# Performance work log

Hardware: AMD Instinct MI355X
Metric: run time of the kernel (lower is better)

The kernel has to match this reference:

```python
import math
import jax, jax.numpy as jnp
from jax import lax
import numpy as np

D_MODEL = 2048
BATCH = 4
SEQ = 2048
DEPTH = 4

RET_HEADS = 4
RET_DIM = 128
FOX_HEADS = 4
FOX_DIM = 128
DSA_HEADS = 4
DSA_DIM = 128
DSA_Q_RANK = 512
IDX_HEADS = 16
IDX_DIM = 64
DSA_TOPK = 256
SSD_HEADS = 16
SSD_HEAD_DIM = 64
SSD_GROUPS = 2
SSD_STATE = 128
SSD_CONV = 4
SSD_INNER = SSD_HEADS * SSD_HEAD_DIM
SSD_XBC = SSD_INNER + 2 * SSD_GROUPS * SSD_STATE
D_FF = 4 * D_MODEL
N_BUCKETS = 32
MAX_DISTANCE = 128
Q_BLOCK = 128
CHUNK = 128
EPS = 1e-6
N_BRANCH = 4
BRANCH_WIDTHS = (RET_HEADS * RET_DIM, FOX_HEADS * FOX_DIM, DSA_HEADS * DSA_DIM, SSD_INNER)
IN_SIZES = (
    RET_HEADS * RET_DIM, RET_HEADS * RET_DIM, RET_HEADS * RET_DIM, RET_HEADS * RET_DIM,
    FOX_HEADS * FOX_DIM, FOX_HEADS * FOX_DIM, FOX_HEADS * FOX_DIM, FOX_HEADS,
    DSA_Q_RANK, DSA_DIM, DSA_DIM, IDX_DIM, IDX_HEADS,
    SSD_INNER, SSD_XBC, SSD_HEADS,
    N_BRANCH * D_MODEL,
)
IN_TOTAL = sum(IN_SIZES)


def rms_norm(x, g):
    xf = x.astype(jnp.float32)
    y = xf * lax.rsqrt(jnp.mean(xf * xf, axis=-1, keepdims=True) + EPS)
    return (y * g.astype(jnp.float32)).astype(x.dtype)


def split_axis(t, sizes, axis):
    return jnp.split(t, np.cumsum(sizes)[:-1].tolist(), axis=axis)


def heads(t, n):
    return t.reshape(t.shape[0], t.shape[1], n, -1)


def rotary(x, pos):
    half = x.shape[-1] // 2
    inv = 1.0 / (10000.0 ** (jnp.arange(half, dtype=jnp.float32) / half))
    ang = pos.astype(jnp.float32)[:, None] * inv[None, :]
    cos, sin = jnp.cos(ang)[:, None, :], jnp.sin(ang)[:, None, :]
    x1, x2 = x[..., :half], x[..., half:]
    return jnp.concatenate([x1 * cos - x2 * sin, x1 * sin + x2 * cos], axis=-1)


def t5_bucket(dist):
    max_exact = N_BUCKETS // 2
    d = jnp.maximum(dist, 0)
    log_ratio = jnp.log(jnp.maximum(d, 1).astype(jnp.float32) / max_exact) / math.log(MAX_DISTANCE / max_exact)
    large = jnp.minimum(max_exact + (log_ratio * (N_BUCKETS - max_exact)).astype(jnp.int32), N_BUCKETS - 1)
    return jnp.where(d < max_exact, d, large)


def retention(q, k, v, g):
    B, S, H, Dh = q.shape
    n = S // CHUNK
    pos = jnp.arange(S)
    q = rotary(q.astype(jnp.float32), pos)
    k = rotary(k.astype(jnp.float32), pos) * (Dh ** -0.5)
    v = v.astype(jnp.float32)
    log_gamma = jnp.log1p(-jnp.exp2(-5.0 - jnp.arange(H, dtype=jnp.float32)))
    qc = q.reshape(B, n, CHUNK, H, Dh)
    kc = k.reshape(B, n, CHUNK, H, Dh)
    vc = v.reshape(B, n, CHUNK, H, Dh)
    i = jnp.arange(CHUNK, dtype=jnp.float32)
    rel = i[:, None] - i[None, :]
    decay = jnp.where(rel >= 0, jnp.exp(log_gamma[:, None, None] * jnp.maximum(rel, 0.0)), 0.0)
    scores = jnp.einsum('bnihd,bnjhd->bnhij', qc, kc) * decay
    y_inner = jnp.einsum('bnhij,bnjhd->bnihd', scores, vc)
    k_dec = jnp.exp(log_gamma[None, :] * (CHUNK - 1.0 - i)[:, None])
    q_dec = jnp.exp(log_gamma[None, :] * (i + 1.0)[:, None])
    chunk_kv = jnp.einsum('bnjhd,jh,bnjhe->bnhde', kc, k_dec, vc)
    chunk_decay = jnp.exp(log_gamma * CHUNK)[None, :, None, None]

    def step(state, kv):
        return chunk_decay * state + kv, state

    _, prev = lax.scan(step, jnp.zeros((B, H, Dh, Dh), jnp.float32), jnp.moveaxis(chunk_kv, 1, 0))
    prev = jnp.moveaxis(prev, 0, 1)
    y_cross = jnp.einsum('bnihd,ih,bnhde->bnihe', qc, q_dec, prev)
    y = (y_inner + y_cross).reshape(B, S, H, Dh)
    yc = y - jnp.mean(y, axis=-1, keepdims=True)
    y = yc * lax.rsqrt(jnp.mean(yc * yc, axis=-1, keepdims=True) + EPS)
    out = jax.nn.silu(g.astype(jnp.float32)) * y
    return out.reshape(B, S, H * Dh)


def forgetting_attention(q, k, v, f_logit, qn_g, kn_g):
    B, S, H, Dh = q.shape
    nb = S // Q_BLOCK
    q = rms_norm(q.astype(jnp.float32), qn_g) * (Dh ** -0.5)
    k = rms_norm(k.astype(jnp.float32), kn_g)
    v = v.astype(jnp.float32)
    F = jnp.cumsum(jax.nn.log_sigmoid(f_logit.astype(jnp.float32)), axis=1)
    FT = F.transpose(0, 2, 1)
    qb = q.reshape(B, nb, Q_BLOCK, H, Dh).transpose(1, 0, 2, 3, 4)
    Fb = F.reshape(B, nb, Q_BLOCK, H).transpose(1, 0, 3, 2)
    tb = jnp.arange(S).reshape(nb, Q_BLOCK)
    s_idx = jnp.arange(S)

    def block(args):
        qi, Fi, ti = args
        logits = jnp.einsum('bqhd,bshd->bhqs', qi, k) + (Fi[..., None] - FT[:, :, None, :])
        logits = jnp.where((s_idx[None, :] <= ti[:, None])[None, None], logits, -jnp.inf)
        p = jax.nn.softmax(logits, axis=-1)
        return jnp.einsum('bhqs,bshd->bqhd', p, v)

    out = lax.map(block, (qb, Fb, tb))
    return out.transpose(1, 0, 2, 3, 4).reshape(B, S, H * Dh)


def sparse_attention(c_q, k, v, idx_k, idx_w, cq_g, w_uq, w_qidx, qn_g, kn_g, rel_bias):
    B, S, _ = c_q.shape
    nb = S // Q_BLOCK
    topk = min(DSA_TOPK, S // 4)
    cq = rms_norm(c_q, cq_g)
    q = rms_norm((cq @ w_uq).reshape(B, S, DSA_HEADS, DSA_DIM).astype(jnp.float32), qn_g) * (DSA_DIM ** -0.5)
    q_idx = (cq @ w_qidx).reshape(B, S, IDX_HEADS, IDX_DIM).astype(jnp.float32) * (IDX_DIM ** -0.5)
    w_h = idx_w.astype(jnp.float32) * (IDX_HEADS ** -0.5)
    k_idx = idx_k.astype(jnp.float32)
    k = rms_norm(k.astype(jnp.float32), kn_g)
    v = v.astype(jnp.float32)
    bias_table = rel_bias.astype(jnp.float32)
    qb = q.reshape(B, nb, Q_BLOCK, DSA_HEADS, DSA_DIM).transpose(1, 0, 2, 3, 4)
    qib = q_idx.reshape(B, nb, Q_BLOCK, IDX_HEADS, IDX_DIM).transpose(1, 0, 2, 3, 4)
    wb = w_h.reshape(B, nb, Q_BLOCK, IDX_HEADS).transpose(1, 0, 2, 3)
    tb = jnp.arange(S).reshape(nb, Q_BLOCK)
    s_idx = jnp.arange(S)
    gather = jax.vmap(lambda kb, sb: kb[sb])

    def block(args):
        qi, qidx_i, wi, ti = args
        score = jax.nn.relu(jnp.einsum('bqhd,bsd->bqhs', qidx_i, k_idx))
        score = jnp.einsum('bqh,bqhs->bqs', wi, score)
        score = jnp.where((s_idx[None, :] <= ti[:, None])[None], score, -jnp.inf)
        _, sel = lax.top_k(score, topk)
        valid = sel <= ti[None, :, None]
        k_sel = gather(k, sel)
        v_sel = gather(v, sel)
        bias = bias_table[t5_bucket(ti[None, :, None] - sel)].transpose(0, 3, 1, 2)
        logits = jnp.einsum('bqhd,bqkd->bhqk', qi, k_sel) + bias
        logits = jnp.where(valid[:, None], logits, -jnp.inf)
        p = jax.nn.softmax(logits, axis=-1)
        return jnp.einsum('bhqk,bqkd->bqhd', p, v_sel)

    out = lax.map(block, (qb, qib, wb, tb))
    return out.transpose(1, 0, 2, 3, 4).reshape(B, S, DSA_HEADS * DSA_DIM)


def segsum_exp(a_cs):
    L = a_cs.shape[-1]
    mask = jnp.tril(jnp.ones((L, L), dtype=bool))
    diff = a_cs[..., :, None] - a_cs[..., None, :]
    return jnp.where(mask, jnp.exp(jnp.where(mask, diff, 0.0)), 0.0)


def ssd_mixer(z, xbc, dt_raw, conv_w, conv_b, dt_bias, a_log, d_skip, norm_g):
    B, S, _ = xbc.shape
    G, R, P, N = SSD_GROUPS, SSD_HEADS // SSD_GROUPS, SSD_HEAD_DIM, SSD_STATE
    n = S // CHUNK
    conv = lax.conv_general_dilated(
        xbc.astype(jnp.float32), conv_w.astype(jnp.float32)[:, None, :], window_strides=(1,),
        padding=[(SSD_CONV - 1, 0)], dimension_numbers=('NWC', 'WIO', 'NWC'),
        feature_group_count=SSD_XBC)
    xbc = jax.nn.silu(conv + conv_b.astype(jnp.float32))
    xs, Bm, Cm = split_axis(xbc, (SSD_INNER, G * N, G * N), axis=-1)
    xs = xs.reshape(B, S, G, R, P)
    dt = jax.nn.softplus(dt_raw.astype(jnp.float32) + dt_bias.astype(jnp.float32)).reshape(B, S, G, R)
    A = -jnp.exp(a_log.astype(jnp.float32)).reshape(G, R)
    xc = (xs * dt[..., None]).reshape(B, n, CHUNK, G, R, P)
    Bc = Bm.reshape(B, n, CHUNK, G, N)
    Cc = Cm.reshape(B, n, CHUNK, G, N)
    a = (dt * A).reshape(B, n, CHUNK, G, R).transpose(0, 3, 4, 1, 2)
    a_cs = jnp.cumsum(a, axis=-1)
    cb = jnp.einsum('bnlgk,bnsgk->bgnls', Cc, Bc)
    y_diag = jnp.einsum('bgnls,bgrnls,bnsgrp->bnlgrp', cb, segsum_exp(a_cs), xc)
    decay_states = jnp.exp(a_cs[..., -1:] - a_cs)
    states = jnp.einsum('bnlgk,bgrnl,bnlgrp->bngrpk', Bc, decay_states, xc)
    chunk_decay = jnp.exp(a_cs[..., -1])

    def step(state, inp):
        st, dec = inp
        return dec[..., None, None] * state + st, state

    _, prev = lax.scan(step, jnp.zeros((B, G, R, P, N), jnp.float32),
                       (jnp.moveaxis(states, 1, 0), jnp.moveaxis(chunk_decay, -1, 0)))
    prev = jnp.moveaxis(prev, 0, 1)
    y_off = jnp.einsum('bnlgk,bngrpk,bgrnl->bnlgrp', Cc, prev, jnp.exp(a_cs))
    y = (y_diag + y_off).reshape(B, S, G, R, P) + d_skip.astype(jnp.float32).reshape(G, R)[..., None] * xs
    gated = y.reshape(B, S, SSD_INNER) * jax.nn.silu(z.astype(jnp.float32))
    gated = rms_norm(gated.reshape(B, S, G, SSD_INNER // G), norm_g.reshape(G, SSD_INNER // G))
    return gated.reshape(B, S, SSD_INNER)


def setup_inputs(seed: int = 0) -> dict:
    key = jax.random.key(seed)
    ks = jax.random.split(key, 32)
    f32 = jnp.float32

    def nrm(k, shape, fan_in):
        return jax.random.normal(k, shape, f32) * (fan_in ** -0.5)

    def gain(k, shape):
        return 1.0 + 0.02 * jax.random.normal(k, shape, f32)

    dt0 = jnp.exp(jax.random.uniform(ks[16], (DEPTH, SSD_HEADS), f32, math.log(1e-3), math.log(1e-1)))
    br_keys = jax.random.split(ks[20], N_BRANCH)
    w_br = jnp.concatenate([nrm(br_keys[i], (DEPTH, w, D_MODEL), w) for i, w in enumerate(BRANCH_WIDTHS)], axis=1)
    return {
        "x": jax.random.normal(ks[0], (BATCH, SEQ, D_MODEL), f32),
        "norm1_g": gain(ks[1], (DEPTH, D_MODEL)),
        "w_in": nrm(ks[2], (DEPTH, D_MODEL, IN_TOTAL), D_MODEL),
        "gate_b": 0.02 * jax.random.normal(ks[3], (DEPTH, N_BRANCH * D_MODEL), f32),
        "fox_f_b": jax.random.uniform(ks[4], (DEPTH, FOX_HEADS), f32, 1.0, 5.0),
# ... rest of the reference not shown
```

## Files before the change

### kernel.hip

```cpp
#include <hip/hip_runtime.h>
#include <cstdio>
#include <cstdint>

#ifndef MK_PER_PHASE
#define MK_PER_PHASE 0
#endif
#ifndef REPEAT_PH
#define REPEAT_PH -1
#endif
#ifndef REP_UM
#define REP_UM 0xFF
#endif
#ifndef PHMASK
#define PHMASK 0xFFFFu
#endif
#define PH_ON(k) ((PHMASK >> (k)) & 1u)
#ifndef UM
#define UM 0xFF
#endif

#define DI __device__ __forceinline__
#define LAS __attribute__((address_space(3)))
#define GAS __attribute__((address_space(1)))
typedef unsigned short bf16_t;
typedef short bf16x8 __attribute__((ext_vector_type(8)));
typedef short s16x4 __attribute__((ext_vector_type(4)));
typedef float f32x2 __attribute__((ext_vector_type(2)));
typedef float f32x4 __attribute__((ext_vector_type(4)));
typedef float f32x16 __attribute__((ext_vector_type(16)));
typedef unsigned u32x2 __attribute__((ext_vector_type(2)));
typedef unsigned u32x4 __attribute__((ext_vector_type(4)));
typedef __bf16 bf16x2_t __attribute__((ext_vector_type(2)));
typedef GAS unsigned gu32;
typedef LAS unsigned char* ldsp;

constexpr int NB = 4, SEQ = 2048, DM = 2048, DEPTH = 4, MTOK = NB * SEQ;
constexpr int DFF = 8192, IN_TOTAL = 15204;
constexpr int NMIX = 7168, NGATE = 8192, NIN = NMIX + NGATE;
constexpr int NUP = 1536, KUP = 512, KBR = 2560;
constexpr float EPS = 1e-6f;
constexpr float LOG2E = 1.4426950408889634f;
constexpr int C_RQ = 0, C_RK = 512, C_RV = 1024, C_RG = 1536, C_FQ = 2048, C_FK = 2560, C_FV = 3072, C_DCQ = 3584, C_DK = 4096, C_DV = 4224,
              C_IK = 4352, C_SZ = 4416, C_SX = 5440, C_SB = 6464, C_SC = 6720, C_IW = 6976, C_SDT = 6992, C_FF = 7008, C_MIXEND = 7012;
constexpr int O_RET = 0, O_FOX = 512, O_DSA = 1024, O_SSD = 1536;

constexpr size_t MiB = 1u << 20;
constexpr size_t WS_CTL = 0, CTL_ZERO_BYTES = 1 * MiB;
constexpr size_t WL_IN = 0, WL_UP = WL_IN + (size_t)NIN * DM * 2, WL_BR = WL_UP + (size_t)NUP * KUP * 2, WL_OUT = WL_BR + (size_t)DM * KBR * 2,
                 WL_FF1 = WL_OUT + (size_t)DM * DM * 2, WL_FF2 = WL_FF1 + (size_t)DFF * DM * 2, WL_SIZE = WL_FF2 + (size_t)DM * DFF * 2;
constexpr size_t WS_W = 2 * MiB;
constexpr size_t WS_ACT = ((WS_W + DEPTH * WL_SIZE + MiB - 1) / MiB) * MiB;
constexpr size_t WS_XRES = WS_ACT, WS_X1 = WS_XRES + 64 * MiB, WS_HN = WS_X1 + 64 * MiB, WS_MIX = WS_HN + 32 * MiB, WS_GATES = WS_MIX + 112 * MiB,
                 WS_QUP = WS_GATES + 128 * MiB, WS_OALL = WS_QUP + 24 * MiB, WS_MERGED = WS_OALL + 40 * MiB, WS_FFH = WS_MERGED + 32 * MiB,
                 WS_SCORES = WS_FFH + 128 * MiB, WS_KVS = WS_SCORES + 64 * MiB, WS_PREVR = WS_KVS + 16 * MiB, WS_ST = WS_PREVR + 8 * MiB,
                 WS_PREVS = WS_ST + 32 * MiB, WS_XBCC = WS_PREVS + 16 * MiB, WS_ACS = WS_XBCC + 24 * MiB, WS_BS = WS_ACS + 1 * MiB, WS_SSQH = WS_BS + 1 * MiB, WS_SSP = WS_SSQH + 1 * MiB, WS_FOXKN = WS_SSP + 1 * MiB, WS_DSAKN = WS_FOXKN + 8 * MiB, WS_MSK = WS_DSAKN + 2 * MiB,
                 WS_END = WS_MSK + 2 * MiB;
constexpr int CW_BAR = 4096;
constexpr int CW_QUEUE = 16384;
constexpr int NQUEUE = 16;

constexpr int LDS_BYTES = 147456;
constexpr int LDS_WORK = 143360;
constexpr int LDS_MISC = LDS_WORK;

DI float bf2f(unsigned short b) { return __uint_as_float(((unsigned)b) << 16); }
DI float bflo(unsigned u) { return __uint_as_float(u << 16); }
DI float bfhi(unsigned u) { return __uint_as_float(u & 0xffff0000u); }
DI unsigned pk2(float lo, float hi) { f32x2 v = {lo, hi}; bf16x2_t b = __builtin_convertvector(v, bf16x2_t); return __builtin_bit_cast(unsigned, b); }
DI unsigned short f2bf(float f) { return (unsigned short)(pk2(f, 0.f) & 0xffffu); }
DI bf16x8 pack8(float a0, float a1, float a2, float a3, float a4, float a5, float a6, float a7) {
    u32x4 p; p.x = pk2(a0, a1); p.y = pk2(a2, a3); p.z = pk2(a4, a5); p.w = pk2(a6, a7); return __builtin_bit_cast(bf16x8, p); }
DI void unpack8(const u32x4 v, float (&f)[8]) { f[0] = bflo(v.x); f[1] = bfhi(v.x); f[2] = bflo(v.y); f[3] = bfhi(v.y); f[4] = bflo(v.z); f[5] = bfhi(v.z); f[6] = bflo(v.w); f[7] = bfhi(v.w); }
DI float sigmoidf_(float x) { return __builtin_amdgcn_rcpf(1.f + __builtin_amdgcn_exp2f(-LOG2E * x)); }
DI float siluf_(float x) { return x * __builtin_amdgcn_rcpf(1.f + __builtin_amdgcn_exp2f(-LOG2E * x)); }
#define MFMA32(a, b, c) __builtin_amdgcn_mfma_f32_32x32x16_bf16((a), (b), (c), 0, 0, 0)
DI int crow(int i, int h) { return (i & 3) + 8 * (i >> 2) + 4 * h; }
DI s16x4 trrd(ldsp p) { return __builtin_bit_cast(s16x4, __builtin_amdgcn_ds_read_tr16_b64_v4i16((LAS s16x4*)p)); }
DI bf16x8 tr_pair(ldsp p, int off2) { s16x4 lo = trrd(p), hi = trrd(p + off2); return __builtin_shufflevector(lo, hi, 0, 1, 2, 3, 4, 5, 6, 7); }
DI float shidx(float v, int src) { return __int_as_float(__builtin_amdgcn_ds_bpermute(src << 2, __float_as_int(v))); }
DI float shx(float v, int m, int lane) { return shidx(v, lane ^ m); }
DI void store_pair_t21(bf16_t* rowp, int k, u32x2 a, u32x2 b, int h) {
    const auto rx = __builtin_amdgcn_permlane32_swap(a.x, b.x, false, false), ry = __builtin_amdgcn_permlane32_swap(a.y, b.y, false, false);
    u32x4 w; w.x = rx[0]; w.y = ry[0]; w.z = rx[1]; w.w = ry[1];
    *(u32x4*)(rowp + 8 * k + (h ? 8 : 0)) = w;
}
DI f32x16 zero16() { f32x16 z; for (int i = 0; i < 16; ++i) z[i] = 0.f; return z; }

#define XB_TMO      128
#define XB_XCNT(j)  (256  + 64 * (j))
#define XB_XSUB(j)  (1280 + 64 * (j))
#define XB_XGEN(j)  (2304 + 64 * (j))
#define XB_TOP      3328
#define XB_TOPGEN   3392
#define XCD_BAR_WORDS 3456
#define XB_SPIN_CAP (1u << 18)
DI unsigned xb_ld(unsigned* p)              { return __hip_atomic_load(p, __ATOMIC_RELAXED, __HIP_MEMORY_SCOPE_AGENT); }
DI unsigned xb_add(unsigned* p, unsigned v) { return __hip_atomic_fetch_add(p, v, __ATOMIC_RELAXED, __HIP_MEMORY_SCOPE_AGENT); }
DI unsigned xb_xcc_id() { return (unsigned)__builtin_amdgcn_s_getreg((3 << 11) | 20) & 0xFu; }
#define XB_SPIN(cond, bar) do { unsigned _sp = 0; while (cond) { __builtin_amdgcn_s_sleep(1); \
    if ((++_sp & 255u) == 0u) { if (xb_ld(&(bar)[XB_TMO])) break; if (_sp > XB_SPIN_CAP) { atomicAdd(&(bar)[XB_TMO], 1u); break; } } } } while (0)
struct XcdBarrier { unsigned* bar; unsigned x; volatile LAS unsigned* st; };
DI XcdBarrier xcd_barrier_post(unsigned* bar, volatile LAS unsigned* st) {
    XcdBarrier b; b.bar = bar; b.x = xb_xcc_id(); b.st = st;
    if (threadIdx.x == 0) (void)xb_add(&bar[XB_XCNT(b.x)], 1u);
    return b;
}
DI void xcd_barrier_complete(unsigned* bar, unsigned x, unsigned& nloc, unsigned& nx) {
    const unsigned G = gridDim.x * gridDim.y * gridDim.z;
    unsigned sum, cnt, mine, sp = 0u;
// ... 119 lines not shown
            PG8_WAIT_V(8); PG8_WAIT_L(0); PG8_BAR; PG8_MMA(0, 0, At, B0); PG8_MMA(0, 1, At, B1); PG8_BAR; PG8_SCHED;
            PG8_LDA(At, 1, 1); PG8_STAGE(PG8_SB(1, 0), b3, voffB); PG8_STAGE(PG8_SB(1, 1), b3 + hstepB, voffB); PG8_STAGE(PG8_SA(1, 0), a3, voffA);
            PG8_WAIT_V(8); PG8_WAIT_L(0); PG8_BAR; PG8_MMA(1, 0, At, B0); PG8_MMA(1, 1, At, B1); PG8_BAR; PG8_SCHED;
        }
        if (wr == 0) PG8_BAR;
        if constexpr (Epi::ROWSCALE) {
            LAS float* tab = (LAS float*)(lds + STAGE_BYTES);
            if (tid < 256) { const float t = ((rsA[0] + rsA[1]) + (rsA[2] + rsA[3])) + ((rsB[0] + rsB[1]) + (rsB[2] + rsB[3])); tab[tid] = __builtin_amdgcn_rsqf(t * (1.f / (float)DM) + EPS); }
            PG8_WAIT_L(0); PG8_BAR; asm volatile("" ::: "memory");
        }
        E(acc, cur, wr, wc, fr, fq, lds);
        if (!has_next) break;
#pragma unroll
        for (int a = 0; a < 2; ++a)
#pragma unroll
            for (int b = 0; b < 2; ++b)
#pragma unroll
                for (int m = 0; m < 4; ++m)
#pragma unroll
                    for (int n = 0; n < 2; ++n) acc[a][b][m][n] = (f32x4){0.f, 0.f, 0.f, 0.f};
        cur = nxt; cA = nA; cB = nB; ++ui;
        if constexpr (Epi::HAS_MID) { PG8_BAR; E.prep(lds, cur, tid); PG8_WAIT_L(0); PG8_BAR; }
        if (wr == 1) PG8_BAR;
    }
    PG8_WAIT_V(0);
    PG8_BAR;
#undef PG8_SA
#undef PG8_SB
#undef PG8_STAGE
#undef PG8_LDA
#undef PG8_LDB
#undef PG8_MMA
#undef PG8_WAIT_V
#undef PG8_WAIT_L
#undef PG8_BAR
#undef PG8_SCHED
}

DI void store8(bf16_t* p, const f32x4 v0, const f32x4 v1) { u32x4 w; w.x = pk2(v0[0], v0[1]); w.y = pk2(v0[2], v0[3]); w.z = pk2(v1[0], v1[1]); w.w = pk2(v1[2], v1[3]); *(u32x4*)p = w; }
struct EpiIn {
    static constexpr bool PERM = true, HAS_MID = false, ROWSCALE = true;
    bf16_t* mix; bf16_t* gates; const float* gate_b; const float* ssp;
    DI void operator()(const Acc& acc, const Unit& u, int wr, int wc, int fr, int fq, ldsp lds) const {
        const int row0 = u.pm * BM + wr * 64 + fr; const LAS float* tab = (const LAS float*)(lds + STAGE_BYTES);
        if (u.pn < NMIX / BM) {
            const int col0 = u.pn * BM + wc * 32 + 8 * fq;
#pragma unroll
            for (int ai = 0; ai < 2; ++ai)
#pragma unroll
                for (int m = 0; m < 4; ++m) { const float rs = tab[wr * 64 + fr + ai * HALF + m * 16]; bf16_t* rowp = mix + (size_t)(row0 + ai * HALF + m * 16) * NMIX + col0;
#pragma unroll
                    for (int bj = 0; bj < 2; ++bj) store8(rowp + bj * HALF, acc[ai][bj][m][0] * rs, acc[ai][bj][m][1] * rs); }
        } else {
            const int col0 = (u.pn - NMIX / BM) * BM + wc * 32 + 8 * fq;
            f32x4 bv[2][2];
#pragma unroll
            for (int bj = 0; bj < 2; ++bj)
#pragma unroll
                for (int n = 0; n < 2; ++n) bv[bj][n] = *(const f32x4*)(gate_b + col0 + bj * HALF + 4 * n);
#pragma unroll
            for (int ai = 0; ai < 2; ++ai)
#pragma unroll
                for (int m = 0; m < 4; ++m) { const float rs = tab[wr * 64 + fr + ai * HALF + m * 16]; bf16_t* rowp = gates + (size_t)(row0 + ai * HALF + m * 16) * NGATE + col0;
#pragma unroll
                    for (int bj = 0; bj < 2; ++bj) { f32x4 v0 = acc[ai][bj][m][0] * rs + bv[bj][0], v1 = acc[ai][bj][m][1] * rs + bv[bj][1];
#pragma unroll
                        for (int j = 0; j < 4; ++j) { v0[j] = fmaxf(sigmoidf_(v0[j]), 1e-20f); v1[j] = fmaxf(sigmoidf_(v1[j]), 1e-20f); }
                        store8(rowp + bj * HALF, v0, v1); } }
        }
    }
};
template <int ACT  > struct EpiBf16 {
    static constexpr bool PERM = true, HAS_MID = false, ROWSCALE = (ACT == 1);
    bf16_t* O; int ldc; const float* ssp;
    DI void operator()(const Acc& acc, const Unit& u, int wr, int wc, int fr, int fq, ldsp lds) const {
        const int row0 = u.pm * BM + wr * 64 + fr, col0 = u.pn * BM + wc * 32 + 8 * fq; const LAS float* tab = (const LAS float*)(lds + STAGE_BYTES);
#pragma unroll
        for (int ai = 0; ai < 2; ++ai)
#pragma unroll
            for (int m = 0; m < 4; ++m) { bf16_t* rowp = O + (size_t)(row0 + ai * HALF + m * 16) * ldc + col0;
                float rs2 = 1.f; if (ACT == 1) { const float rs = tab[wr * 64 + fr + ai * HALF + m * 16]; rs2 = rs * rs; }
#pragma unroll
                for (int bj = 0; bj < 2; ++bj) { f32x4 v0 = acc[ai][bj][m][0], v1 = acc[ai][bj][m][1];
                    if (ACT == 1) {
#pragma unroll
                        for (int j = 0; j < 4; ++j) { const float a = fmaxf(v0[j], 0.f), b = fmaxf(v1[j], 0.f); v0[j] = a * a * rs2; v1[j] = b * b * rs2; } }
                    store8(rowp + bj * HALF, v0, v1); } }
    }
};
template <int RES, int OUTF> struct EpiResid {
    static constexpr bool PERM = true, HAS_MID = false, ROWSCALE = false;
    const void* resid; float* out; bf16_t* xb; float* ssp; int ldc;
    DI void operator()(const Acc& acc, const Unit& u, int wr, int wc, int fr, int fq, ldsp lds) const {
        const int row0 = u.pm * BM + wr * 64 + fr, col0 = u.pn * BM + wc * 32 + 8 * fq;
#pragma unroll
        for (int ai = 0; ai < 2; ++ai) {
            f32x4 rf[RES == 0 ? 4 : 1][2][2]; u32x4 rw[RES == 1 ? 4 : 1][2];
#pragma unroll
            for (int m = 0; m < 4; ++m) { const size_t off = (size_t)(row0 + ai * HALF + m * 16) * ldc + col0;
#pragma unroll
                for (int bj = 0; bj < 2; ++bj) {
                    if (RES == 0) { rf[RES == 0 ? m : 0][bj][0] = *(const f32x4*)((const float*)resid + off + bj * HALF); rf[RES == 0 ? m : 0][bj][1] = *(const f32x4*)((const float*)resid + off + bj * HALF + 4); }
                    else rw[RES == 1 ? m : 0][bj] = *(const u32x4*)((const bf16_t*)resid + off + bj * HALF); } }
#pragma unroll
            for (int m = 0; m < 4; ++m) { const int row = row0 + ai * HALF + m * 16; const size_t off = (size_t)row * ldc + col0; float ss = 0.f;
#pragma unroll
                for (int bj = 0; bj < 2; ++bj) { f32x4 r0, r1;
                    if (RES == 0) { r0 = rf[RES == 0 ? m : 0][bj][0]; r1 = rf[RES == 0 ? m : 0][bj][1]; }
                    else { float f[8]; unpack8(rw[RES == 1 ? m : 0][bj], f); r0 = (f32x4){f[0], f[1], f[2], f[3]}; r1 = (f32x4){f[4], f[5], f[6], f[7]}; }
                    const f32x4 o0 = r0 + acc[ai][bj][m][0], o1 = r1 + acc[ai][bj][m][1];
                    if (OUTF) { *(f32x4*)(out + off + bj * HALF) = o0; *(f32x4*)(out + off + bj * HALF + 4) = o1; }
                    else { ss += ((o0[0] * o0[0] + o0[1] * o0[1]) + (o0[2] * o0[2] + o0[3] * o0[3])) + ((o1[0] * o1[0] + o1[1] * o1[1]) + (o1[2] * o1[2] + o1[3] * o1[3])); store8(xb + off + bj * HALF, o0, o1); } }
                if (!OUTF) { ss += shx(ss, 16, fr + 16 * fq); ss += shx(ss, 32, fr + 16 * fq); if (fq == 0) ((LAS float*)(lds + STAGE_BYTES))[(wr * 64 + fr + ai * HALF + m * 16) * 4 + wc] = ss; } } }
        if (!OUTF) {
            asm volatile("s_waitcnt lgkmcnt(0)" ::: "memory"); __builtin_amdgcn_s_barrier(); asm volatile("" ::: "memory");
            const int t = 64 * (4 * wr + wc) + fr + 16 * fq;
            if (t < 256) { const f32x4 q = *(const LAS f32x4*)(lds + STAGE_BYTES + t * 16); ssp[(size_t)(u.pm * BM + t) * 8 + u.pn] = (q[0] + q[1]) + (q[2] + q[3]); }
        }
    }
};
struct EpiMerge {
    static constexpr bool PERM = true, HAS_MID = true, ROWSCALE = false;
    bf16_t* O; const bf16_t* gates; const float* ssqh;
    DI bool is_mid(int t) const { return t == 8 || t == 16 || t == 24 || t == 32; }
    DI void prep(ldsp lds, const Unit& u, int tid) const {
        if (tid < 256) { const f32x4* p = (const f32x4*)(ssqh + (size_t)(u.pm * BM + tid) * 16); const f32x4 a = p[0], b = p[1], c = p[2], d = p[3];
            const float s0 = ((a[0] + a[1]) + (a[2] + a[3])) + ((b[0] + b[1]) + (b[2] + b[3])), s1 = ((c[0] + c[1]) + (c[2] + c[3])) + ((d[0] + d[1]) + (d[2] + d[3]));
            LAS float* tab = (LAS float*)(lds + STAGE_BYTES) + 2 * tid; tab[0] = __builtin_amdgcn_rsqf(s0 * (1.f / 512.f) + EPS); tab[1] = __builtin_amdgcn_rsqf(s1 * (1.f / 512.f) + EPS); }
    }
    DI void ld8(const bf16_t* p, float (&f)[8]) const { unpack8(*(const u32x4*)p, f); }
    DI void mid(Acc& acc, const Unit& u, int t, int wr, int wc, int fr, int fq, ldsp lds) const {
        int row0 = u.pm * BM + wr * 64 + fr; asm volatile("" : "+v"(row0));
        const int col0 = u.pn * BM + wc * 32 + 8 * fq;
        const int seg = t >> 3;
        const int bnum = (seg - 1) * DM, bden = (seg > 3 ? 3 : seg) * DM;
        const unsigned m3 = (seg == 3) ? 0xffffffffu : 0u, m4 = (seg == 4) ? 0xffffffffu : 0u, one = 0x3f800000u;
        const LAS f32x2* tab = (const LAS f32x2*)(lds + STAGE_BYTES);
#pragma unroll
        for (int ai = 0; ai < 2; ++ai)
#pragma unroll
          for (int mh = 0; mh < 2; ++mh) {
            u32x4 gn[2][2], gd[2][2];
#pragma unroll
            for (int m2 = 0; m2 < 2; ++m2) { const bf16_t* gr = gates + (size_t)(row0 + ai * HALF + (2 * mh + m2) * 16) * NGATE + col0;
#pragma unroll
                for (int bj = 0; bj < 2; ++bj) { gn[m2][bj] = *(const u32x4*)(gr + bnum + bj * HALF); gd[m2][bj] = *(const u32x4*)(gr + bden + bj * HALF); } }
#pragma unroll
            for (int m2 = 0; m2 < 2; ++m2) { const int m = 2 * mh + m2; const f32x2 r = tab[wr * 64 + fr + ai * HALF + m * 16];
                const unsigned u0 = __float_as_uint(r[0]), u1 = __float_as_uint(r[1]);
                const float sa = __uint_as_float((u0 & m4) | (one & ~m4)), sb = __uint_as_float((u0 & m3) | (u1 & m4) | (one & ~(m3 | m4)));
                const float rr = sa * __builtin_amdgcn_rcpf(sb);
#pragma unroll
                for (int bj = 0; bj < 2; ++bj) { float num[8], den[8]; unpack8(gn[m2][bj], num); unpack8(gd[m2][bj], den);
#pragma unroll
                    for (int j = 0; j < 4; ++j) { acc[ai][bj][m][0][j] *= num[j] * __builtin_amdgcn_rcpf(den[j]) * rr; acc[ai][bj][m][1][j] *= num[4 + j] * __builtin_amdgcn_rcpf(den[4 + j]) * rr; } } }
            asm volatile("" ::: "memory"); }
    }
    DI void operator()(const Acc& acc, const Unit& u, int wr, int wc, int fr, int fq, ldsp lds) const {
        const int row0 = u.pm * BM + wr * 64 + fr, col0 = u.pn * BM + wc * 32 + 8 * fq;
        const LAS f32x2* tab = (const LAS f32x2*)(lds + STAGE_BYTES);
#pragma unroll
        for (int ai = 0; ai < 2; ++ai) {
            u32x4 gg[4][2];
#pragma unroll
            for (int m = 0; m < 4; ++m)
#pragma unroll
                for (int bj = 0; bj < 2; ++bj) gg[m][bj] = *(const u32x4*)(gates + (size_t)(row0 + ai * HALF + m * 16) * NGATE + 3 * DM + col0 + bj * HALF);
#pragma unroll
            for (int m = 0; m < 4; ++m) { const int row = row0 + ai * HALF + m * 16; const float r1 = tab[wr * 64 + fr + ai * HALF + m * 16][1];
#pragma unroll
                for (int bj = 0; bj < 2; ++bj) { float g[8]; unpack8(gg[m][bj], g); f32x4 v0 = acc[ai][bj][m][0], v1 = acc[ai][bj][m][1];
#pragma unroll
                    for (int j = 0; j < 4; ++j) { v0[j] *= g[j] * r1; v1[j] *= g[4 + j] * r1; }
                    store8(O + (size_t)row * DM + col0 + bj * HALF, v0, v1); } }
            asm volatile("" ::: "memory"); }
    }
};
}

struct Params {
    const float* x; const float* norm1_g; const float* w_in; const float* gate_b; const float* fox_f_b; const float* fox_qn_g; const float* fox_kn_g;
    const float* dsa_cq_g; const float* dsa_w_uq; const float* dsa_w_qidx; const float* dsa_qn_g; const float* dsa_kn_g; const float* rel_bias;
    const float* ssd_conv_w; const float* ssd_conv_b; const float* ssd_dt_bias; const float* ssd_a_log; const float* ssd_d; const float* ssd_norm_g;
    const float* w_br; const float* w_out; const float* norm2_g; const float* w_ff1; const float* w_ff2;
    float* out; unsigned char* ws;
    int ph_lo, ph_hi, rep, pad;
};
struct Ctx {
    ldsp lds; int tid, lane, wave, G, bid;
    gu32* ctl;
};
DI Ctx fresh(const Ctx& c0) { Ctx c = c0; int t = c0.tid; asm volatile("" : "+v"(t)); c.tid = t; c.lane = t & 63; c.wave = __builtin_amdgcn_readfirstlane(t >> 6); return c; }
DI Params freshp(const Params& p0) { Params p = p0; GAS unsigned char* w = (GAS unsigned char*)p0.ws; asm volatile("" : "+s"(w)); p.ws = (unsigned char*)w; return p; }
typedef __attribute__((address_space(4))) const Params* kargp;
DI Params loadp() {
#if defined(__HIP_DEVICE_COMPILE__)
    kargp k = (kargp)__builtin_amdgcn_kernarg_segment_ptr(); asm volatile("" : "+s"(k)); Params p = *k;
    GAS unsigned char* w = (GAS unsigned char*)p.ws; asm volatile("" : "+s"(w)); p.ws = (unsigned char*)w; return p;
#else
    return Params{};
#endif
}
DI bf16_t* wsb(const Params& p, size_t off) { return (bf16_t*)(p.ws + off); }
DI float*  wsf(const Params& p, size_t off) { return (float*)(p.ws + off); }

DI int next_unit(const Ctx& c, int layer, int q) {
    volatile LAS int* slot = (volatile LAS int*)(c.lds + LDS_MISC);
    __syncthreads();
    int qi = (layer * NQUEUE + q) * 64; asm volatile("" : "+s"(qi));
    if (c.tid == 0) *slot = (int)__hip_atomic_fetch_add((unsigned*)(c.ctl + CW_QUEUE + qi), 1u, __ATOMIC_RELAXED, __HIP_MEMORY_SCOPE_AGENT);
    __syncthreads();
    return *slot;
}

DI int in_dest_row(int n) {
    if (n < 3584) return n;
    if (n < 3588) return C_FF + (n - 3584);
    if (n < 4420) return n - 4;
    if (n < 4436) return C_IW + (n - 4420);
    if (n < 6996) return n - 20;
    if (n < 7012) return n - 4;
    return n + (NMIX - 7012);
}
template <int MAP>
DI void transpose_item(const float* W, int K, int N, bf16_t* WT, int ldk, int row_off, const float* kscale, LAS float* scr, int item, int lane) {
    const int nblk = (N + 63) / 64, kb = item / nblk, nb = item % nblk, k0 = 64 * kb, n0 = 64 * nb;
    const int nq = n0 + 4 * (lane & 15); const bool nok = nq < N;
    f32x4 v[16];
#pragma unroll
    for (int i = 0; i < 16; ++i) { const int kk = 4 * i + (lane >> 4); v[i] = nok ? *(const f32x4*)(W + (size_t)(k0 + kk) * N + nq) : (f32x4){0.f, 0.f, 0.f, 0.f}; }
    const int c = lane & 7;
    f32x4 s0 = {1.f, 1.f, 1.f, 1.f}, s1 = s0; if (kscale) { s0 = *(const f32x4*)(kscale + k0 + 8 * c); s1 = *(const f32x4*)(kscale + k0 + 8 * c + 4); }
#pragma unroll
    for (int i = 0; i < 16; ++i) { const int kk = 4 * i + (lane >> 4); LAS float* d = scr + kk * 65 + 4 * (lane & 15); d[0] = v[i][0]; d[1] = v[i][1]; d[2] = v[i][2]; d[3] = v[i][3]; }
    asm volatile("s_waitcnt lgkmcnt(0)" ::: "memory");
#pragma unroll
    for (int j = 0; j < 8; ++j) { const int n = (lane >> 3) + 8 * j; const LAS float* s = scr + (8 * c) * 65 + n;
        u32x4 o; o.x = pk2(s[0 * 65] * s0[0], s[1 * 65] * s0[1]); o.y = pk2(s[2 * 65] * s0[2], s[3 * 65] * s0[3]); o.z = pk2(s[4 * 65] * s1[0], s[5 * 65] * s1[1]); o.w = pk2(s[6 * 65] * s1[2], s[7 * 65] * s1[3]);
        if (n0 + n < N) { const int dr = MAP ? in_dest_row(n0 + n) : row_off + n0 + n; *(u32x4*)(WT + (size_t)dr * ldk + k0 + 8 * c) = o; } }
    asm volatile("s_waitcnt lgkmcnt(0)" ::: "memory");
}
constexpr int I_IN = (DM / 64) * ((IN_TOTAL + 63) / 64), I_UQ = (KUP / 64) * (512 / 64), I_QI = (KUP / 64) * (1024 / 64), I_BR = (KBR / 64) * (DM / 64),
              I_OUT = (DM / 64) * (DM / 64), I_F1 = (DM / 64) * (DFF / 64), I_F2 = (DFF / 64) * (DM / 64), PER_LAYER = I_IN + I_UQ + I_QI + I_BR + I_OUT + I_F1 + I_F2;
DI void convert_items(const Params& p0, const Ctx& c0, int l, int lo, int hi, int wv, int nw) {
    const Ctx c = fresh(c0); const Params p = freshp(p0);
    LAS float* scr = (LAS float*)(c.lds + c.wave * 16640);
    unsigned char* wl = p.ws + WS_W + (size_t)l * WL_SIZE;
    for (int it = lo + wv; it < hi; it += nw) {
        int r = it;
        if (r < I_IN) { transpose_item<1>(p.w_in + (size_t)l * DM * IN_TOTAL, DM, IN_TOTAL, (bf16_t*)(wl + WL_IN), DM, 0, p.norm1_g + l * DM, scr, r, c.lane); continue; } r -= I_IN;
        if (r < I_UQ) { transpose_item<0>(p.dsa_w_uq + (size_t)l * KUP * 512, KUP, 512, (bf16_t*)(wl + WL_UP), KUP, 0, p.dsa_cq_g + l * KUP, scr, r, c.lane); continue; } r -= I_UQ;
        if (r < I_QI) { transpose_item<0>(p.dsa_w_qidx + (size_t)l * KUP * 1024, KUP, 1024, (bf16_t*)(wl + WL_UP), KUP, 512, p.dsa_cq_g + l * KUP, scr, r, c.lane); continue; } r -= I_QI;
        if (r < I_BR) { transpose_item<0>(p.w_br + (size_t)l * KBR * DM, KBR, DM, (bf16_t*)(wl + WL_BR), KBR, 0, nullptr, scr, r, c.lane); continue; } r -= I_BR;
        if (r < I_OUT) { transpose_item<0>(p.w_out + (size_t)l * DM * DM, DM, DM, (bf16_t*)(wl + WL_OUT), DM, 0, nullptr, scr, r, c.lane); continue; } r -= I_OUT;
        if (r < I_F1) { transpose_item<0>(p.w_ff1 + (size_t)l * DM * DFF, DM, DFF, (bf16_t*)(wl + WL_FF1), DM, 0, p.norm2_g + l * DM, scr, r, c.lane); continue; } r -= I_F1;
        transpose_item<0>(p.w_ff2 + (size_t)l * DFF * DM, DFF, DM, (bf16_t*)(wl + WL_FF2), DFF, 0, nullptr, scr, r, c.lane);
    }
}
constexpr int CV_B = 3072;
DI void convert_on_idle(const Params& p, const Ctx& c, int l, int lo, int hi, int nunits) {
    const int first_idle = nunits % c.G;
    if (first_idle == 0) convert_items(p, c, l, lo, hi, c.bid * 8 + c.wave, c.G * 8);
    else if (c.bid >= first_idle) convert_items(p, c, l, lo, hi, (c.bid - first_idle) * 8 + c.wave, (c.G - first_idle) * 8);
}
DI void p0_prologue(const Params& p0, const Ctx& c0) {
    const Ctx c = fresh(c0); const Params p = freshp(p0);
    convert_items(p, c, 0, 0, I_IN, c.bid * 8 + c.wave, c.G * 8);
    constexpr int PADROWS = NMIX - C_MIXEND, CH = DM / 8;
    for (int i = (c.bid * 512 + c.tid); i < DEPTH * PADROWS * CH; i += c.G * 512) { const int l = i / (PADROWS * CH), r = (i / CH) % PADROWS, ch = i % CH;
        *(u32x4*)((bf16_t*)(p.ws + WS_W + (size_t)l * WL_SIZE + WL_IN) + (size_t)(C_MIXEND + r) * DM + ch * 8) = (u32x4){0u, 0u, 0u, 0u}; }
}

DI float wave_sum(float v, int lane) {
#pragma unroll
    for (int o = 1; o < 64; o <<= 1) v += shx(v, o, lane);
    return v;
}
DI void xprep_phase(const Ctx& c0, const float* x, bf16_t* xb, float* ssp) {
    const Ctx c = fresh(c0);
    const int gw = c.bid * 8 + c.wave, NGW = c.G * 8;
    for (int m = gw; m < MTOK; m += NGW) {
        const f32x4* xr = (const f32x4*)(x + (size_t)m * DM) + c.lane;
        f32x4 v[8]; float s = 0.f;
#pragma unroll
        for (int j = 0; j < 8; ++j) { v[j] = xr[64 * j]; s += (v[j][0] * v[j][0] + v[j][1] * v[j][1]) + (v[j][2] * v[j][2] + v[j][3] * v[j][3]); }
        s = wave_sum(s, c.lane);
        u32x2* o = (u32x2*)(xb + (size_t)m * DM) + c.lane;
#pragma unroll
        for (int j = 0; j < 8; ++j) { u32x2 w; w.x = pk2(v[j][0], v[j][1]); w.y = pk2(v[j][2], v[j][3]); o[64 * j] = w; }
        if (c.lane < 8) ssp[(size_t)m * 8 + c.lane] = (c.lane == 0) ? s : 0.f;
    }
}

DI void scan_phase(const Params& p0, const Ctx& c0) {
    const Ctx c = fresh(c0); const Params p = freshp(p0);
    const float* kvs = wsf(p, WS_KVS); bf16_t* prevr = wsb(p, WS_PREVR); const float* st = wsf(p, WS_ST); bf16_t* prevs = wsb(p, WS_PREVS); const float* acs = wsf(p, WS_ACS);
    const int gt = c.bid * 512 + c.tid, NT = c.G * 512;
    for (int e = gt; e < 16 * 4096; e += NT) {
        const int bh = e / 4096, q = e % 4096, h = bh & 3;
        const float cd = __expf(128.f * log1pf(-exp2f(-5.f - (float)h)));
        f32x4 kv[16];
#pragma unroll
        for (int n = 0; n < 16; ++n) kv[n] = *(const f32x4*)(kvs + ((size_t)(bh * 16 + n) * 16384) + (size_t)q * 4);
        f32x4 s = {0.f, 0.f, 0.f, 0.f};
#pragma unroll
        for (int n = 0; n < 16; ++n) { const size_t o = ((size_t)(bh * 16 + n) * 16384) + (size_t)q * 4;
            u32x2 w; w.x = pk2(s[0], s[1]); w.y = pk2(s[2], s[3]); *(u32x2*)(prevr + o) = w; s = s * cd + kv[n]; }
    }
    for (int e = gt; e < 64 * 2048; e += NT) {
        const int bhd = e / 2048, q = e % 2048, b = bhd >> 4, hd = bhd & 15;
        f32x4 v[16]; float cd[16];
#pragma unroll
        for (int n = 0; n < 16; ++n) { v[n] = *(const f32x4*)(st + ((size_t)((b * 16 + n) * 16 + hd) * 8192) + (size_t)q * 4); cd[n] = acs[(size_t)(b * SEQ + 128 * n + 127) * 16 + hd]; }
        f32x4 s = {0.f, 0.f, 0.f, 0.f};
#pragma unroll
        for (int n = 0; n < 16; ++n) { const size_t o = ((size_t)((b * 16 + n) * 16 + hd) * 8192) + (size_t)q * 4;
            u32x2 w; w.x = pk2(s[0], s[1]); w.y = pk2(s[2], s[3]); *(u32x2*)(prevs + o) = w; s = s * __expf(cd[n]) + v[n]; }
    }
}

// ... 588 lines not shown
}

constexpr int NPH = 9, NPHASES = 1 + DEPTH * NPH;
enum { Q_IDX = 0, Q_SSDST = 1, Q_RETKV = 2, Q_FOX = 3, Q_DSA = 4, Q_SSDO = 5, Q_RETO = 6, Q_SEL = 7 };
#ifndef LB2
#define LB2 2
#endif
__global__ void __launch_bounds__(512, LB2) fwd(Params pk) {
    extern __shared__ __attribute__((aligned(16))) unsigned char lds_raw[];
    Ctx c; c.lds = (ldsp)lds_raw; c.tid = threadIdx.x; c.lane = c.tid & 63; c.wave = __builtin_amdgcn_readfirstlane(c.tid >> 6); c.G = gridDim.x; c.bid = blockIdx.x;
    c.ctl = (gu32*)(pk.ws + WS_CTL);
    if (c.tid < 64) ((LAS unsigned*)(c.lds + LDS_MISC))[c.tid] = 0u;
    __syncthreads();
#if MK_PER_PHASE
#define GRID_BAR() do { } while (0)
#else
    XcdBarrier bar = xcd_barrier_post((unsigned*)(c.ctl + CW_BAR), (volatile LAS unsigned*)(c.lds + LDS_MISC) + 8);
#define GRID_BAR() xcd_barrier(bar)
#endif
    const int lo = pk.ph_lo, hi = pk.ph_hi, rep = pk.rep;
#define IN(k) (lo <= (k) && (k) < hi)
#define SEAM(k) do { if (IN((k) + 1)) GRID_BAR(); } while (0)
#define PHASE(k, ...) if (PH_ON((k) + 1) && IN(pb + (k))) { const Params p = loadp(); unsigned char* wl = p.ws + WS_W + (size_t)l * WL_SIZE; (void)wl; __VA_ARGS__ SEAM(pb + (k)); }
    if (PH_ON(0) && IN(0)) { const Params p = loadp(); p0_prologue(p, c); xprep_phase(c, p.x, wsb(p, WS_HN), wsf(p, WS_SSP)); SEAM(0); }
#pragma unroll 1
    for (int l = 0; l < DEPTH; ++l) {
        const int pb = 1 + l * NPH;
        PHASE(0, {
            pg8::Gemm g{wsb(p, WS_HN), (const bf16_t*)(wl + WL_IN), MTOK, NIN, DM, DM, DM}; pg8::StaticOrder S; S.init(MTOK, NIN, c.G, c.bid);
            pg8::EpiIn E{wsb(p, WS_MIX), wsb(p, WS_GATES), p.gate_b + (size_t)l * NGATE, wsf(p, WS_SSP)};
            pg8::gemm_phase(c.lds, g, S, E);
            convert_on_idle(p, c, l, I_IN, PER_LAYER, (MTOK / 256) * (NIN / 256)); })
        PHASE(1, {
            pg8::Gemm g{wsb(p, WS_MIX) + C_DCQ, (const bf16_t*)(wl + WL_UP), MTOK, NUP, KUP, NMIX, KUP}; pg8::StaticOrder S; S.init(MTOK, NUP, c.G, c.bid);
            pg8::EpiBf16<0> E{wsb(p, WS_QUP), NUP, nullptr};
            pg8::gemm_phase(c.lds, g, S, E);
            if (l + 1 < DEPTH) convert_on_idle(p, c, l + 1, 0, CV_B, (MTOK / 256) * (NUP / 256)); })
        PHASE(2, {
            if (rep == 0 || ((REP_UM >> Q_IDX) & 1)) for (int u; (u = next_unit(c, l, Q_IDX + 8 * rep)) < 256;) idx_unit(p, c, u);
            if (rep == 0 || ((REP_UM >> Q_SSDST) & 1)) for (int u; (u = next_unit(c, l, Q_SSDST + 8 * rep)) < 256;) ssdst_unit(p, c, l, u);
            if (rep == 0 || ((REP_UM >> Q_RETKV) & 1)) for (int u; (u = next_unit(c, l, Q_RETKV + 8 * rep)) < 256;) retkv_unit(p, c, u);
            for (int u = c.bid; u < 256; u += c.G) { knorm_unit(p, c, l, u); } })
        PHASE(3, {
            for (int u; (u = next_unit(c, l, Q_SEL + 8 * rep)) < 512;) sel_unit(p, c, u);
            scan_phase(p, c); })
        PHASE(4, {
            if (rep == 0 || ((REP_UM >> Q_DSA) & 1)) for (int u; (u = next_unit(c, l, Q_DSA + 8 * rep)) < 128;) dsa_unit(p, c, l, u);
            if (rep == 0 || ((REP_UM >> Q_FOX) & 1)) for (int u; (u = next_unit(c, l, Q_FOX + 8 * rep)) < 128;) fox_unit(p, c, l, u);
            if (rep == 0 || ((REP_UM >> Q_SSDO) & 1)) for (int u; (u = next_unit(c, l, Q_SSDO + 8 * rep)) < 256;) ssdo_unit(p, c, l, u);
            if (rep == 0 || ((REP_UM >> Q_RETO) & 1)) for (int u; (u = next_unit(c, l, Q_RETO + 8 * rep)) < 256;) reto_unit(p, c, u);
            if (l + 1 < DEPTH) { __syncthreads(); convert_items(p, c, l + 1, CV_B, I_IN, c.bid * 8 + c.wave, c.G * 8); } })
        PHASE(5, {
            pg8::Gemm g{wsb(p, WS_OALL), (const bf16_t*)(wl + WL_BR), MTOK, DM, KBR, KBR, KBR}; pg8::StaticOrder S; S.init(MTOK, DM, c.G, c.bid);
            pg8::EpiMerge E{wsb(p, WS_MERGED), wsb(p, WS_GATES), wsf(p, WS_SSQH)};
            pg8::gemm_phase(c.lds, g, S, E); })
        PHASE(6, {
            pg8::Gemm g{wsb(p, WS_MERGED), (const bf16_t*)(wl + WL_OUT), MTOK, DM, DM, DM, DM}; pg8::StaticOrder S; S.init(MTOK, DM, c.G, c.bid);
            pg8::EpiResid<1, 0> E{wsb(p, WS_HN), nullptr, wsb(p, WS_XRES), wsf(p, WS_SSP), DM};
            pg8::gemm_phase(c.lds, g, S, E); })
        PHASE(7, {
            pg8::Gemm g{wsb(p, WS_XRES), (const bf16_t*)(wl + WL_FF1), MTOK, DFF, DM, DM, DM}; pg8::StaticOrder S; S.init(MTOK, DFF, c.G, c.bid);
            pg8::EpiBf16<1> E{wsb(p, WS_FFH), DFF, wsf(p, WS_SSP)};
            pg8::gemm_phase(c.lds, g, S, E); })
        if (l < DEPTH - 1) {
            PHASE(8, {
                pg8::Gemm g{wsb(p, WS_FFH), (const bf16_t*)(wl + WL_FF2), MTOK, DM, DFF, DFF, DFF}; pg8::StaticOrder S; S.init(MTOK, DM, c.G, c.bid);
                pg8::EpiResid<1, 0> E{wsb(p, WS_XRES), nullptr, wsb(p, WS_HN), wsf(p, WS_SSP), DM};
                pg8::gemm_phase(c.lds, g, S, E); })
        } else {
            PHASE(8, {
                pg8::Gemm g{wsb(p, WS_FFH), (const bf16_t*)(wl + WL_FF2), MTOK, DM, DFF, DFF, DFF}; pg8::StaticOrder S; S.init(MTOK, DM, c.G, c.bid);
                pg8::EpiResid<1, 1> E{wsb(p, WS_XRES), p.out, nullptr, nullptr, DM};
                pg8::gemm_phase(c.lds, g, S, E); })
        }
    }
#undef PHASE
#undef IN
#undef SEAM
}

extern "C" void kernel_launch(void* const* d_in, const int* in_sizes, int n_in, void* d_out, int out_size, void* d_ws, size_t ws_size, hipStream_t stream) {
    static int grid = 0;
    if (grid == 0) {
        if (n_in != 24 || in_sizes[0] != MTOK * DM || out_size != MTOK * DM || ws_size < WS_END) {
            fprintf(stderr, "kernel_launch: unexpected problem (n_in %d, in0 %d, out %d, ws %zu < %zu?); nothing launched\n", n_in, n_in > 0 ? in_sizes[0] : -1, out_size, ws_size, (size_t)WS_END); grid = -1; return; }
        int dev = 0, cus = 0;
        if (hipGetDevice(&dev) != hipSuccess || hipDeviceGetAttribute(&cus, hipDeviceAttributeMultiprocessorCount, dev) != hipSuccess) { grid = -1; return; }
        if (hipFuncSetAttribute((const void*)fwd, hipFuncAttributeMaxDynamicSharedMemorySize, LDS_BYTES) != hipSuccess) { fprintf(stderr, "kernel_launch: hipFuncSetAttribute failed\n"); grid = -1; return; }
        int per_cu = 0;
        if (hipOccupancyMaxActiveBlocksPerMultiprocessor(&per_cu, (const void*)fwd, 512, LDS_BYTES) != hipSuccess || per_cu < 1) { fprintf(stderr, "kernel_launch: occupancy query says %d blocks per CU\n", per_cu); }
        (void)hipGetLastError();
        grid = cus;
    }
    if (grid < 0) return;
    (void)hipMemsetAsync((char*)d_ws + WS_CTL, 0, CTL_ZERO_BYTES, stream);
    Params p{};
    const float** pin = (const float**)&p;
    for (int i = 0; i < 24; ++i) pin[i] = (const float*)d_in[i];
    p.out = (float*)d_out; p.ws = (unsigned char*)d_ws;
#if MK_PER_PHASE
    for (int ph = 0; ph < NPHASES; ++ph) { p.ph_lo = ph; p.ph_hi = ph + 1; p.rep = 0; hipLaunchKernelGGL(fwd, dim3(grid), dim3(512), LDS_BYTES, stream, p);
        if ((ph >= 1 && (ph - 1) % NPH == REPEAT_PH) || (ph == 0 && REPEAT_PH == 100)) { p.rep = 1; hipLaunchKernelGGL(fwd, dim3(grid), dim3(512), LDS_BYTES, stream, p); } }
#else
    p.ph_lo = 0; p.ph_hi = NPHASES; hipLaunchKernelGGL(fwd, dim3(grid), dim3(512), LDS_BYTES, stream, p);
#endif
    const hipError_t le = hipPeekAtLastError();
    if (le != hipSuccess) fprintf(stderr, "kernel_launch: launch failed: %s\n", hipGetErrorName(le));
// ... 2 lines not shown
```

Baseline: 5.777 ms.

## Precompute gate ratio products in input-GEMM epilogue to halve merge gate loads

The gate columns of the input projection are permuted so that one lane holds all four branch gates for a channel. The epilogue then computes successive sigmoid ratios (g_k/g_{k+1}, exchanged through permlane32_swap) and stores those instead of raw sigmoids. The merge GEMM's mid-K rescale now loads one precomputed ratio tensor per segment, with a constant ones buffer for the last segment, instead of both a numerator and a denominator plus a reciprocal. It also double-buffers those loads. The cost is a trickier weight permutation and epilogue, and some numerical change from clamping the denominators.

```diff
diff --git a/kernel.hip b/kernel.hip
--- a/kernel.hip
+++ b/kernel.hip
@@ -54,7 +54,7 @@
                  WS_QUP = WS_GATES + 128 * MiB, WS_OALL = WS_QUP + 24 * MiB, WS_MERGED = WS_OALL + 40 * MiB, WS_FFH = WS_MERGED + 32 * MiB,
                  WS_SCORES = WS_FFH + 128 * MiB, WS_KVS = WS_SCORES + 64 * MiB, WS_PREVR = WS_KVS + 16 * MiB, WS_ST = WS_PREVR + 8 * MiB,
                  WS_PREVS = WS_ST + 32 * MiB, WS_XBCC = WS_PREVS + 16 * MiB, WS_ACS = WS_XBCC + 24 * MiB, WS_BS = WS_ACS + 1 * MiB, WS_SSQH = WS_BS + 1 * MiB, WS_SSP = WS_SSQH + 1 * MiB, WS_FOXKN = WS_SSP + 1 * MiB, WS_DSAKN = WS_FOXKN + 8 * MiB, WS_MSK = WS_DSAKN + 2 * MiB,
-                 WS_END = WS_MSK + 2 * MiB;
+                 WS_ONES = WS_MSK + 2 * MiB, WS_END = WS_ONES + 1 * MiB;
 constexpr int CW_BAR = 4096;
 constexpr int CW_QUEUE = 16384;
 constexpr int NQUEUE = 16;
@@ -280,21 +280,24 @@
 #pragma unroll
                     for (int bj = 0; bj < 2; ++bj) store8(rowp + bj * HALF, acc[ai][bj][m][0] * rs, acc[ai][bj][m][1] * rs); }
         } else {
-            const int col0 = (u.pn - NMIX / BM) * BM + wc * 32 + 8 * fq;
-            f32x4 bv[2][2];
-#pragma unroll
-            for (int bj = 0; bj < 2; ++bj)
-#pragma unroll
-                for (int n = 0; n < 2; ++n) bv[bj][n] = *(const f32x4*)(gate_b + col0 + bj * HALF + 4 * n);
+            const int ch8 = (u.pn - NMIX / BM) * 64 + wc * 16 + 8 * (fq & 1), ch0 = ch8 + 4 * (fq >> 1), h = fq >> 1;
+            f32x4 bv[4];
+#pragma unroll
+            for (int i = 0; i < 4; ++i) bv[i] = *(const f32x4*)(gate_b + i * DM + ch0);
 #pragma unroll
             for (int ai = 0; ai < 2; ++ai)
 #pragma unroll
-                for (int m = 0; m < 4; ++m) { const float rs = tab[wr * 64 + fr + ai * HALF + m * 16]; bf16_t* rowp = gates + (size_t)(row0 + ai * HALF + m * 16) * NGATE + col0;
-#pragma unroll
-                    for (int bj = 0; bj < 2; ++bj) { f32x4 v0 = acc[ai][bj][m][0] * rs + bv[bj][0], v1 = acc[ai][bj][m][1] * rs + bv[bj][1];
-#pragma unroll
-                        for (int j = 0; j < 4; ++j) { v0[j] = fmaxf(sigmoidf_(v0[j]), 1e-20f); v1[j] = fmaxf(sigmoidf_(v1[j]), 1e-20f); }
-                        store8(rowp + bj * HALF, v0, v1); } }
+                for (int m = 0; m < 4; ++m) { const float rs = tab[wr * 64 + fr + ai * HALF + m * 16]; bf16_t* rowp = gates + (size_t)(row0 + ai * HALF + m * 16) * NGATE + ch8;
+                    f32x4 d[4], e[4];
+#pragma unroll
+                    for (int i = 0; i < 4; ++i) { const f32x4 x = acc[ai][i >> 1][m][i & 1] * rs + bv[i];
+#pragma unroll
+                        for (int j = 0; j < 4; ++j) { d[i][j] = fminf(1.f + __builtin_amdgcn_exp2f(-LOG2E * x[j]), 1e20f); e[i][j] = __builtin_amdgcn_rcpf(d[i][j]); } }
+#pragma unroll
+                    for (int k = 0; k < 4; k += 2) { const f32x4 ra = e[k] * d[k + 1], rb = (k + 1 < 3) ? e[k + 1] * d[k + 1 < 3 ? k + 2 : 3] : e[3];
+                        const auto rx = __builtin_amdgcn_permlane32_swap(pk2(ra[0], ra[1]), pk2(rb[0], rb[1]), false, false), ry = __builtin_amdgcn_permlane32_swap(pk2(ra[2], ra[3]), pk2(rb[2], rb[3]), false, false);
+                        u32x4 w; w.x = rx[0]; w.y = ry[0]; w.z = rx[1]; w.w = ry[1];
+                        *(u32x4*)(rowp + (k + h) * DM) = w; } }
         }
     }
 };
@@ -349,7 +352,7 @@
 };
 struct EpiMerge {
     static constexpr bool PERM = true, HAS_MID = true, ROWSCALE = false;
-    bf16_t* O; const bf16_t* gates; const float* ssqh;
+    bf16_t* O; const bf16_t* gates; const float* ssqh; const bf16_t* ones;
     DI bool is_mid(int t) const { return t == 8 || t == 16 || t == 24 || t == 32; }
     DI void prep(ldsp lds, const Unit& u, int tid) const {
         if (tid < 256) { const f32x4* p = (const f32x4*)(ssqh + (size_t)(u.pm * BM + tid) * 16); const f32x4 a = p[0], b = p[1], c = p[2], d = p[3];
@@ -357,31 +360,33 @@
             LAS float* tab = (LAS float*)(lds + STAGE_BYTES) + 2 * tid; tab[0] = __builtin_amdgcn_rsqf(s0 * (1.f / 512.f) + EPS); tab[1] = __builtin_amdgcn_rsqf(s1 * (1.f / 512.f) + EPS); }
     }
     DI void ld8(const bf16_t* p, float (&f)[8]) const { unpack8(*(const u32x4*)p, f); }
+    DI void ldb(u32x4 (&g)[2][2], const bf16_t* pl, size_t pitch, int row0, int b) const {
+#pragma unroll
+        for (int m2 = 0; m2 < 2; ++m2)
+#pragma unroll
+            for (int bj = 0; bj < 2; ++bj) g[m2][bj] = *(const u32x4*)(pl + (size_t)(row0 + (b >> 1) * HALF + (2 * (b & 1) + m2) * 16) * pitch + bj * HALF);
+    }
     DI void mid(Acc& acc, const Unit& u, int t, int wr, int wc, int fr, int fq, ldsp lds) const {
         int row0 = u.pm * BM + wr * 64 + fr; asm volatile("" : "+v"(row0));
         const int col0 = u.pn * BM + wc * 32 + 8 * fq;
         const int seg = t >> 3;
-        const int bnum = (seg - 1) * DM, bden = (seg > 3 ? 3 : seg) * DM;
+        const bf16_t* pl = (seg < 4 ? gates + (seg - 1) * DM : ones) + col0; const size_t pitch = seg < 4 ? (size_t)NGATE : (size_t)0;
         const unsigned m3 = (seg == 3) ? 0xffffffffu : 0u, m4 = (seg == 4) ? 0xffffffffu : 0u, one = 0x3f800000u;
         const LAS f32x2* tab = (const LAS f32x2*)(lds + STAGE_BYTES);
-#pragma unroll
-        for (int ai = 0; ai < 2; ++ai)
-#pragma unroll
-          for (int mh = 0; mh < 2; ++mh) {
-            u32x4 gn[2][2], gd[2][2];
-#pragma unroll
-            for (int m2 = 0; m2 < 2; ++m2) { const bf16_t* gr = gates + (size_t)(row0 + ai * HALF + (2 * mh + m2) * 16) * NGATE + col0;
-#pragma unroll
-                for (int bj = 0; bj < 2; ++bj) { gn[m2][bj] = *(const u32x4*)(gr + bnum + bj * HALF); gd[m2][bj] = *(const u32x4*)(gr + bden + bj * HALF); } }
+        u32x4 gb[2][2][2];
+        ldb(gb[0], pl, pitch, row0, 0);
+#pragma unroll
+        for (int b = 0; b < 4; ++b) { const int ai = b >> 1, mh = b & 1;
+            if (b + 1 < 4) ldb(gb[(b + 1) & 1], pl, pitch, row0, b + 1);
 #pragma unroll
             for (int m2 = 0; m2 < 2; ++m2) { const int m = 2 * mh + m2; const f32x2 r = tab[wr * 64 + fr + ai * HALF + m * 16];
                 const unsigned u0 = __float_as_uint(r[0]), u1 = __float_as_uint(r[1]);
                 const float sa = __uint_as_float((u0 & m4) | (one & ~m4)), sb = __uint_as_float((u0 & m3) | (u1 & m4) | (one & ~(m3 | m4)));
                 const float rr = sa * __builtin_amdgcn_rcpf(sb);
 #pragma unroll
-                for (int bj = 0; bj < 2; ++bj) { float num[8], den[8]; unpack8(gn[m2][bj], num); unpack8(gd[m2][bj], den);
-#pragma unroll
-                    for (int j = 0; j < 4; ++j) { acc[ai][bj][m][0][j] *= num[j] * __builtin_amdgcn_rcpf(den[j]) * rr; acc[ai][bj][m][1][j] *= num[4 + j] * __builtin_amdgcn_rcpf(den[4 + j]) * rr; } } }
+                for (int bj = 0; bj < 2; ++bj) { float q[8]; unpack8(gb[b & 1][m2][bj], q);
+#pragma unroll
+                    for (int j = 0; j < 4; ++j) { acc[ai][bj][m][0][j] *= q[j] * rr; acc[ai][bj][m][1][j] *= q[4 + j] * rr; } } }
             asm volatile("" ::: "memory"); }
     }
     DI void operator()(const Acc& acc, const Unit& u, int wr, int wc, int fr, int fq, ldsp lds) const {
@@ -448,7 +453,8 @@
     if (n < 4436) return C_IW + (n - 4420);
     if (n < 6996) return n - 20;
     if (n < 7012) return n - 4;
-    return n + (NMIX - 7012);
+    const int g = n - 7012, i = g >> 11, ch = g & 2047, tp = ch >> 6, cl = ch & 63;
+    return NMIX + 256 * tp + 128 * (i >> 1) + 32 * (cl >> 4) + 8 * (((cl >> 3) & 1) + 2 * ((cl >> 2) & 1)) + 4 * (i & 1) + (cl & 3);
 }
 template <int MAP>
 DI void transpose_item(const float* W, int K, int N, bf16_t* WT, int ldk, int row_off, const float* kscale, LAS float* scr, int item, int lane) {
@@ -494,6 +500,7 @@
 DI void p0_prologue(const Params& p0, const Ctx& c0) {
     const Ctx c = fresh(c0); const Params p = freshp(p0);
     convert_items(p, c, 0, 0, I_IN, c.bid * 8 + c.wave, c.G * 8);
+    if (c.bid == 0 && c.tid < 256) *(u32x4*)(wsb(p, WS_ONES) + 8 * c.tid) = (u32x4){0x3f803f80u, 0x3f803f80u, 0x3f803f80u, 0x3f803f80u};
     constexpr int PADROWS = NMIX - C_MIXEND, CH = DM / 8;
     for (int i = (c.bid * 512 + c.tid); i < DEPTH * PADROWS * CH; i += c.G * 512) { const int l = i / (PADROWS * CH), r = (i / CH) % PADROWS, ch = i % CH;
         *(u32x4*)((bf16_t*)(p.ws + WS_W + (size_t)l * WL_SIZE + WL_IN) + (size_t)(C_MIXEND + r) * DM + ch * 8) = (u32x4){0u, 0u, 0u, 0u}; }
@@ -1188,7 +1195,7 @@
             if (l + 1 < DEPTH) { __syncthreads(); convert_items(p, c, l + 1, CV_B, I_IN, c.bid * 8 + c.wave, c.G * 8); } })
         PHASE(5, {
             pg8::Gemm g{wsb(p, WS_OALL), (const bf16_t*)(wl + WL_BR), MTOK, DM, KBR, KBR, KBR}; pg8::StaticOrder S; S.init(MTOK, DM, c.G, c.bid);
-            pg8::EpiMerge E{wsb(p, WS_MERGED), wsb(p, WS_GATES), wsf(p, WS_SSQH)};
+            pg8::EpiMerge E{wsb(p, WS_MERGED), wsb(p, WS_GATES), wsf(p, WS_SSQH), wsb(p, WS_ONES)};
             pg8::gemm_phase(c.lds, g, S, E); })
         PHASE(6, {
             pg8::Gemm g{wsb(p, WS_MERGED), (const bf16_t*)(wl + WL_OUT), MTOK, DM, DM, DM, DM}; pg8::StaticOrder S; S.init(MTOK, DM, c.G, c.bid);
```

Result: no change. 5.696 ms, median of 2 (-1.4%).
